# Kernel tuning notes

Hardware: AMD Instinct MI355X
Metric: run time of the kernel (lower is better)

## Reference

```python
"""Two-layer hybrid bidirectional encoder trunk.

Layer 0 (even): RMSNorm -> one combined input projection partitioned among
  mixer A (short gated depthwise width-3 centred convolution, LFM2 style) and
  mixer B (chunked gMLP spatial gating unit, 128x128 position-mixing matrix per
  head group, full matrix since non-causal); each branch multiplied by its own
  SiLU gate path; branches concatenated -> one output projection -> residual.
Layer 1 (odd): RMSNorm -> one combined input projection partitioned among
  mixer C (RWKV-7 time mixing, forward and backward scans with separate
  token-shift / decay / in-context-rate parameters, summed) and mixer D
  (FNet-style real part of the 2-D DFT over (positions, group channels) followed
  by a per-group linear map); SiLU gates; concat -> output projection -> residual.
Final RMSNorm.

Input  x: (BATCH, SEQ, D_MODEL) float32
Output  : (BATCH, SEQ, D_MODEL)
"""
import jax, jax.numpy as jnp
from jax import lax

D_MODEL = 1024
BATCH = 2
SEQ = 8192
DEPTH = 2

N_EVEN = (DEPTH + 1) // 2
N_ODD = DEPTH // 2
RMS_EPS = 1e-6
A_WIDTH = D_MODEL
CONV_WIDTH = 3
B_WIDTH = D_MODEL
B_GROUPS = 8
CHUNK = 128
SGU_LN_EPS = 1e-5
C_WIDTH = D_MODEL
C_HEAD_DIM = 64
C_HEADS = C_WIDTH // C_HEAD_DIM
DECAY_LORA = 64
AAA_LORA = 64
GN_EPS = 64e-5
RWKV_STREAM = 3 * C_WIDTH + DECAY_LORA + AAA_LORA
RWKV_SPLITS = (C_WIDTH, 2 * C_WIDTH, 3 * C_WIDTH, 3 * C_WIDTH + DECAY_LORA)
D_WIDTH = D_MODEL // 2
D_GROUPS = 4
D_GROUP_DIM = D_WIDTH // D_GROUPS
EVEN_PROJ = 4 * A_WIDTH + 3 * B_WIDTH
EVEN_SPLITS = (A_WIDTH, 2 * A_WIDTH, 3 * A_WIDTH, 4 * A_WIDTH,
               4 * A_WIDTH + B_WIDTH, 4 * A_WIDTH + 2 * B_WIDTH)
ODD_PROJ = RWKV_STREAM + C_WIDTH + 2 * D_WIDTH
ODD_SPLITS = (RWKV_STREAM, RWKV_STREAM + C_WIDTH, RWKV_STREAM + C_WIDTH + D_WIDTH)


def rms_norm(x, g):
    xf = x.astype(jnp.float32)
    y = xf * lax.rsqrt(jnp.mean(xf * xf, axis=-1, keepdims=True) + RMS_EPS)
    return (y * g.astype(jnp.float32)).astype(x.dtype)


def layer_norm(x, g, b, eps):
    xf = x.astype(jnp.float32)
    mu = jnp.mean(xf, axis=-1, keepdims=True)
    var = jnp.mean(jnp.square(xf - mu), axis=-1, keepdims=True)
    y = (xf - mu) * lax.rsqrt(var + eps)
    return (y * g + b).astype(x.dtype)


def shift_prev(p):
    pad = [(0, 0)] * (p.ndim - 2) + [(1, 0), (0, 0)]
    return jnp.pad(p, pad)[..., :-1, :]


def shift_next(p):
    pad = [(0, 0)] * (p.ndim - 2) + [(0, 1), (0, 0)]
    return jnp.pad(p, pad)[..., 1:, :]


def short_conv_branch(h, gate_b, gate_c, conv_w):
    xc = gate_c * h
    y = conv_w[0] * shift_prev(xc) + conv_w[1] * xc + conv_w[2] * shift_next(xc)
    return gate_b * y


def chunked_sgu_branch(u, v, ln_g, ln_b, w_s, b_s):
    bsz, s, c = v.shape
    vn = layer_norm(v, ln_g, ln_b, SGU_LN_EPS)
    vc = vn.reshape(bsz, s // CHUNK, CHUNK, B_GROUPS, c // B_GROUPS)
    mixed = jnp.einsum('gij,bnjgd->bnigd', w_s, vc) + b_s.T[:, :, None]
    return u * mixed.reshape(bsz, s, c)


def wkv7_step(state, inp):
    r, w, k, v, a, b = inp
    sa = jnp.einsum('...ij,...j->...i', state, a)
    state = (state * w[..., None, :] + sa[..., :, None] * b[..., None, :]
             + v[..., :, None] * k[..., None, :])
    y = jnp.einsum('...ij,...j->...i', state, r)
    return state, y


def rwkv7_bidir_branch(p, mu, w0, w2, a0, a2, k_k, k_a, r_k, lnx_g, lnx_b):
    dtype = p.dtype
    bsz, s, _ = p.shape
    pf = p.astype(jnp.float32)
    shifted = jnp.stack([shift_prev(pf), shift_next(pf)])
    q = pf[None] + mu[:, None, None, :] * (shifted - pf[None])
    r, k, v, wd, ad = jnp.split(q, RWKV_SPLITS, axis=-1)
    z_w = w0[:, None, None, :] + jnp.einsum('dbsl,dlc->dbsc', jnp.tanh(wd), w2)
    decay = jnp.exp(-jnp.exp(-jax.nn.softplus(-z_w) - 0.5))
    a = jax.nn.sigmoid(a0[:, None, None, :] + jnp.einsum('dbsl,dlc->dbsc', ad, a2))
    heads = lambda t: t.reshape(t.shape[:3] + (C_HEADS, C_HEAD_DIM))
    kk = heads(k * k_k)
    kk = kk * lax.rsqrt(jnp.maximum(jnp.sum(kk * kk, axis=-1, keepdims=True), 1e-12))
    k = k * (1.0 + (a - 1.0) * k_a)
    r, k, v, decay, a = heads(r), heads(k), heads(v), heads(decay), heads(a)

    def to_scan(t):
        t = jnp.stack([t[0], jnp.flip(t[1], axis=1)])
        return jnp.moveaxis(t, 2, 0)

    init = jnp.zeros((2, bsz, C_HEADS, C_HEAD_DIM, C_HEAD_DIM), jnp.float32)
    xs = (to_scan(r), to_scan(decay), to_scan(k), to_scan(v), to_scan(-kk), to_scan(kk * a))
    _, y = lax.scan(wkv7_step, init, xs)
    y = jnp.moveaxis(y, 0, 2)
    y_sum = y[0] + jnp.flip(y[1], axis=1)
    out = layer_norm(y_sum, lnx_g.reshape(C_HEADS, C_HEAD_DIM),
                     lnx_b.reshape(C_HEADS, C_HEAD_DIM), GN_EPS)
    bonus = jnp.sum(r * k * r_k, axis=-1, keepdims=True) * v
    out = out + bonus[0] + bonus[1]
    return out.reshape(bsz, s, C_WIDTH).astype(dtype)


def fourier_branch(f, w_f):
    bsz, s, c = f.shape
    fg = f.reshape(bsz, s, D_GROUPS, D_GROUP_DIM).astype(jnp.float32)
    spec = jnp.fft.fft2(fg, axes=(1, 3), norm="ortho").real.astype(f.dtype)
    y = jnp.einsum('bsgd,gde->bsge', spec, w_f)
    return y.reshape(bsz, s, c)


def even_layer(h, w_in, conv_w, sgu_ln_g, sgu_ln_b, sgu_w, sgu_b, w_out):
    p = jnp.einsum('bsd,de->bse', h, w_in)
    xa, ba, ca, za, ub, vb, zb = jnp.split(p, EVEN_SPLITS, axis=-1)
    ya = short_conv_branch(xa, ba, ca, conv_w) * jax.nn.silu(za)
    yb = chunked_sgu_branch(ub, vb, sgu_ln_g, sgu_ln_b, sgu_w, sgu_b) * jax.nn.silu(zb)
    return jnp.einsum('bse,ed->bsd', jnp.concatenate([ya, yb], axis=-1), w_out)


def odd_layer(h, w_in, mu, w0, w2, a0, a2, k_k, k_a, r_k, lnx_g, lnx_b, fnet_w, w_out):
    p = jnp.einsum('bsd,de->bse', h, w_in)
    pc, zc, fd, zd = jnp.split(p, ODD_SPLITS, axis=-1)
    yc = rwkv7_bidir_branch(pc, mu, w0, w2, a0, a2, k_k, k_a, r_k, lnx_g, lnx_b) * jax.nn.silu(zc)
    yd = fourier_branch(fd, fnet_w) * jax.nn.silu(zd)
    return jnp.einsum('bse,ed->bsd', jnp.concatenate([yc, yd], axis=-1), w_out)


def setup_inputs(seed: int = 0) -> dict:
    key = jax.random.key(seed)
    ks = iter(jax.random.split(key, 32))
    nrm = lambda shape, scale: scale * jax.random.normal(next(ks), shape, jnp.float32)
    NE, NO = N_EVEN, N_ODD
    return {
        "x": nrm((BATCH, SEQ, D_MODEL), 1.0),
        "e_norm_g": 1.0 + nrm((NE, D_MODEL), 0.02),
        "e_w_in": nrm((NE, D_MODEL, EVEN_PROJ), D_MODEL ** -0.5),
        "e_conv_w": nrm((NE, CONV_WIDTH, A_WIDTH), CONV_WIDTH ** -0.5),
        "e_sgu_ln_g": 1.0 + nrm((NE, B_WIDTH), 0.02),
        "e_sgu_ln_b": nrm((NE, B_WIDTH), 0.02),
        "e_sgu_w": nrm((NE, B_GROUPS, CHUNK, CHUNK), CHUNK ** -0.5),
        "e_sgu_b": 1.0 + nrm((NE, B_GROUPS, CHUNK), 0.01),
        "e_w_out": nrm((NE, A_WIDTH + B_WIDTH, D_MODEL), (A_WIDTH + B_WIDTH) ** -0.5),
        "o_norm_g": 1.0 + nrm((NO, D_MODEL), 0.02),
        "o_w_in": nrm((NO, D_MODEL, ODD_PROJ), D_MODEL ** -0.5),
        "o_mu": jax.random.uniform(next(ks), (NO, 2, RWKV_STREAM), jnp.float32),
        "o_w0": nrm((NO, 2, C_WIDTH), 0.5),
        "o_w2": nrm((NO, 2, DECAY_LORA, C_WIDTH), 0.5 * DECAY_LORA ** -0.5),
        "o_a0": nrm((NO, 2, C_WIDTH), 0.1),
        "o_a2": nrm((NO, 2, AAA_LORA, C_WIDTH), 0.5 * AAA_LORA ** -0.5),
        "o_k_k": 0.85 + nrm((NO, C_WIDTH), 0.05),
        "o_k_a": 1.0 + nrm((NO, C_WIDTH), 0.05),
        "o_r_k": nrm((NO, C_HEADS, C_HEAD_DIM), 0.1),
        "o_lnx_g": 1.0 + nrm((NO, C_WIDTH), 0.02),
        "o_lnx_b": nrm((NO, C_WIDTH), 0.02),
        "o_fnet_w": nrm((NO, D_GROUPS, D_GROUP_DIM, D_GROUP_DIM), D_GROUP_DIM ** -0.5),
        "o_w_out": nrm((NO, C_WIDTH + D_WIDTH, D_MODEL), (C_WIDTH + D_WIDTH) ** -0.5),
        "final_norm_g": 1.0 + nrm((D_MODEL,), 0.02),
    }


def reference(x, e_norm_g, e_w_in, e_conv_w, e_sgu_ln_g, e_sgu_ln_b, e_sgu_w, e_sgu_b, e_w_out,
              o_norm_g, o_w_in, o_mu, o_w0, o_w2, o_a0, o_a2, o_k_k, o_k_a, o_r_k,
              o_lnx_g, o_lnx_b, o_fnet_w, o_w_out, final_norm_g):
    h = x
    for layer in range(DEPTH):
        i = layer // 2
        if layer % 2 == 0:
            h = h + even_layer(rms_norm(h, e_norm_g[i]), e_w_in[i], e_conv_w[i],
                               e_sgu_ln_g[i], e_sgu_ln_b[i], e_sgu_w[i], e_sgu_b[i], e_w_out[i])
        else:
            h = h + odd_layer(rms_norm(h, o_norm_g[i]), o_w_in[i], o_mu[i], o_w0[i], o_w2[i],
                              o_a0[i], o_a2[i], o_k_k[i], o_k_a[i], o_r_k[i],
                              o_lnx_g[i], o_lnx_b[i], o_fnet_w[i], o_w_out[i])
    return rms_norm(h, final_norm_g)
```

## Files before the change

kernel.hip:

```cpp
#include <hip/hip_runtime.h>
#include <hip/hip_cooperative_groups.h>
#include <cstdio>
#include <cstdint>
namespace cg = cooperative_groups;

#ifndef N_LAUNCH_MODE
#define N_LAUNCH_MODE 1
#endif

#ifndef REPMASK
#define REPMASK 0
#endif
#define LAS __attribute__((address_space(3)))
typedef _Float16 h16;
typedef _Float16 h16x8 __attribute__((ext_vector_type(8)));
typedef _Float16 h16x4 __attribute__((ext_vector_type(4)));
typedef float f32x2 __attribute__((ext_vector_type(2)));
typedef float f32x4 __attribute__((ext_vector_type(4)));
typedef float f32x16 __attribute__((ext_vector_type(16)));

constexpr int NTOK = 16384, DM = 1024, SEQ = 8192;
constexpr int LDS_MAIN = 131072;
constexpr int LDS_BYTES = LDS_MAIN + 16;
constexpr int NPHASE = 13;
constexpr size_t MiB = 1024 * 1024;
constexpr size_t WS_W1T = 0;
constexpr size_t WS_W2T = WS_W1T + (size_t)7168 * 1024 * 2;
constexpr size_t WS_W3T = WS_W2T + (size_t)1024 * 2048 * 2;
constexpr size_t WS_W4T = WS_W3T + (size_t)5376 * 1024 * 2;
constexpr size_t WS_STATS = 32 * MiB;
constexpr size_t WS_WSH = WS_STATS + 131072;
constexpr size_t WS_CWT = WS_WSH + 262144;
constexpr size_t WS_SBON = WS_CWT + 262144;
constexpr size_t WS_BAR = 35 * MiB;
constexpr size_t WS_XC = 36 * MiB, WS_G = 68 * MiB, WS_U = 100 * MiB, WS_V = 132 * MiB, WS_YCAT = 164 * MiB;
constexpr size_t WS_O1 = 36 * MiB, WS_PC = 68 * MiB, WS_ZCD = 168 * MiB, WS_FD = 216 * MiB;

namespace pg8 {
constexpr int BM = 256, BK = 64, HALF = 128, HTB = HALF * BK * 2, STAGE_BYTES = 8 * HTB, NXCD = 8, WGM = 8;
__host__ __device__ __forceinline__ int lds_byte(int r, int c) { const int st = (r >> 4) * 2 + (c >> 5), rr = r & 15, cc = c & 31, ob = rr * 64 + cc * 2; return st * 1024 + (ob ^ (((ob >> 9) & 1) << 5)); }
__host__ __device__ __forceinline__ void stage_rc(int b, int& R, int& C) { const int st = b / 1024, sb = b % 1024, swz = sb ^ (((sb >> 9) & 1) << 5); R = (st >> 1) * 16 + swz / 64; C = (st & 1) * 32 + (swz % 64) / 2; }
struct Unit { int pm, pn; };
struct Gemm { const h16* A; const h16* Bt; int M, N, K; };
struct StaticOrder {
    int nM, nN, nwg, G, c;
    __host__ __device__ void init(int M, int N, int G_, int c_) { nM = M / BM; nN = N / BM; nwg = nM * nN; G = G_; c = c_; }
    __host__ __device__ bool next(int i, Unit& u) const {
        const long L = (long)i * G + c; if (L >= nwg) return false;
        int wgid = (int)L; { const int q = nwg / NXCD, r = nwg % NXCD, xcd = wgid % NXCD, off = wgid / NXCD; wgid = (xcd < r ? xcd * (q + 1) : r * (q + 1) + (xcd - r) * q) + off; }
        const int nig = WGM * nN, gid = wgid / nig, fm = gid * WGM, gsz = (nM - fm) < WGM ? (nM - fm) : WGM;
        u.pm = fm + ((wgid % nig) % gsz); u.pn = (wgid % nig) / gsz; return true;
    }
};
template <class Epi>
__device__ __forceinline__ void gemm_phase(LAS unsigned char* lds, const Gemm g, const StaticOrder& S, const Epi& E) {
    const int tid = threadIdx.x, wid = __builtin_amdgcn_readfirstlane(tid >> 6), lane = tid & 63, wr = wid >> 2, wc = wid & 3, fr = lane & 15, fq = lane >> 4;
    const int K = g.K, nt = K / BK;
    unsigned voffA[2], voffB[2];
#pragma unroll
    for (int i = 0; i < 2; ++i) { int R, C; stage_rc(tid * 16 + i * 8192, R, C); voffA[i] = (unsigned)(R * K + C) * 2u; voffB[i] = voffA[i]; }
    const size_t kstep = (size_t)(BK * 2);
    const size_t hstep = (size_t)HALF * K * 2;
    const size_t tstep = 2 * hstep;
    const unsigned ldsw = (unsigned)wid * 1024u;
    const int aoff = lds_byte(wr * 64 + fr, fq * 8), boff = lds_byte(wc * 32 + fr, fq * 8);
#define PG8_SA(b, h) (((b) * 2 + (h)) * HTB)
#define PG8_SB(b, h) ((4 + (b) * 2 + (h)) * HTB)
#define PG8_STAGE(bufoff, gbase, voff) do { _Pragma("unroll") for (int _i = 0; _i < 2; ++_i) \
        __builtin_amdgcn_global_load_lds((const unsigned*)((const char*)(gbase) + (voff)[_i]), (LAS unsigned*)(lds + (bufoff) + ldsw + _i * 8192), 16, 0, 0); } while (0)
#define PG8_LDA(dst, b, h) do { _Pragma("unroll") for (int m = 0; m < 4; ++m) _Pragma("unroll") for (int k = 0; k < 2; ++k) dst[m][k] = *(const LAS h16x8*)(lds + PG8_SA(b, h) + aoff + m * 2048 + k * 1024); } while (0)
#define PG8_LDB(dst, b, h) do { _Pragma("unroll") for (int n = 0; n < 2; ++n) _Pragma("unroll") for (int k = 0; k < 2; ++k) dst[n][k] = *(const LAS h16x8*)(lds + PG8_SB(b, h) + boff + n * 2048 + k * 1024); } while (0)
#define PG8_MMA(ai, bj, At, Bt) do { __builtin_amdgcn_s_setprio(1); _Pragma("unroll") for (int m = 0; m < 4; ++m) _Pragma("unroll") for (int n = 0; n < 2; ++n) _Pragma("unroll") for (int k = 0; k < 2; ++k) \
        acc[ai][bj][m][n] = __builtin_amdgcn_mfma_f32_16x16x32_f16(Bt[n][k], At[m][k], acc[ai][bj][m][n], 0, 0, 0); __builtin_amdgcn_s_setprio(0); } while (0)
#define PG8_WAIT_V(n) asm volatile("s_waitcnt vmcnt(" #n ")" ::: "memory")
#define PG8_WAIT_L(n) asm volatile("s_waitcnt lgkmcnt(" #n ")" ::: "memory")
#define PG8_BAR __builtin_amdgcn_s_barrier()
#define PG8_SCHED __builtin_amdgcn_sched_barrier(0)
    Unit cur, nxt; int ui = 0;
    if (!S.next(0, cur)) return;
    f32x4 acc[2][2][4][2];
#pragma unroll
    for (int a = 0; a < 2; ++a)
#pragma unroll
        for (int b = 0; b < 2; ++b)
#pragma unroll
            for (int m = 0; m < 4; ++m)
#pragma unroll
                for (int n = 0; n < 2; ++n) acc[a][b][m][n] = (f32x4){0.f, 0.f, 0.f, 0.f};
// ... 337 lines not shown
        const h16x8 xp = tp < SEQ - 1 ? *(const h16x8*)(XC + (size_t)(t + 1) * 1024 + c8) : zero;
        const h16x8 gg = *(const h16x8*)(G + (size_t)t * 1024 + c8);
        h16x8 o;
#pragma unroll
        for (int e = 0; e < 8; ++e) { const float y = cw[c8 + e] * (float)xm[e] + cw[1024 + c8 + e] * (float)x0[e] + cw[2048 + c8 + e] * (float)xp[e]; o[e] = (h16)(y * (float)gg[e]); }
        *(h16x8*)(YC + (size_t)t * 2048 + c8) = o;
    }
    const float* ST = (const float*)(p.ws + WS_STATS); const h16* WSH = (const h16*)(p.ws + WS_WSH);
    const float* lng = p.in[4]; const float* lnb = p.in[5]; const float* bs = p.in[7];
    LAS h16* vnT = (LAS h16*)lds;
    for (int it = blockIdx.x; it < 1024; it += gridDim.x) {
        const int g = it & 7, bn = it >> 3, t0 = bn * 128;
        __syncthreads();
#pragma unroll
        for (int q = 0; q < 4; ++q) { const int pc = tid + 512 * q, j = pc >> 4, d8 = (pc & 15) * 8;
            const h16x8 v = *(const h16x8*)(V + (size_t)(t0 + j) * 1024 + g * 128 + d8);
            const float mu = ST[2 * (t0 + j)], rs = ST[2 * (t0 + j) + 1];
#pragma unroll
            for (int e = 0; e < 8; ++e) vnT[(d8 + e) * 136 + j] = (h16)(((float)v[e] - mu) * rs * lng[g * 128 + d8 + e] + lnb[g * 128 + d8 + e]); }
        __syncthreads();
        const int itile = wave >> 1, dt0 = (wave & 1) * 2;
        f32x16 acc0, acc1;
#pragma unroll
        for (int e = 0; e < 16; ++e) { acc0[e] = 0.f; acc1[e] = 0.f; }
        const h16* Arow = WSH + ((size_t)g * 128 + itile * 32 + (lane & 31)) * 128 + 8 * (lane >> 5);
        const LAS h16* B0p = vnT + (dt0 * 32 + (lane & 31)) * 136 + 8 * (lane >> 5);
        const LAS h16* B1p = B0p + 32 * 136;
#pragma unroll
        for (int ks = 0; ks < 8; ++ks) {
            const h16x8 a = *(const h16x8*)(Arow + 16 * ks);
            const h16x8 b0 = *(const LAS h16x8*)(B0p + 16 * ks), b1 = *(const LAS h16x8*)(B1p + 16 * ks);
            acc0 = __builtin_amdgcn_mfma_f32_32x32x16_f16(a, b0, acc0, 0, 0, 0);
            acc1 = __builtin_amdgcn_mfma_f32_32x32x16_f16(a, b1, acc1, 0, 0, 0);
        }
#pragma unroll
        for (int r = 0; r < 16; ++r) { const int i = itile * 32 + (r & 3) + 8 * (r >> 2) + 4 * (lane >> 5); const size_t t = (size_t)(t0 + i);
            const float bias = bs[g * 128 + i];
            const int d0 = g * 128 + dt0 * 32 + (lane & 31);
            YC[t * 2048 + 1024 + d0] = (h16)((acc0[r] + bias) * (float)U[t * 1024 + d0]);
            YC[t * 2048 + 1024 + d0 + 32] = (h16)((acc1[r] + bias) * (float)U[t * 1024 + d0 + 32]); }
    }
}

__device__ __forceinline__ void phase_norm1(const Params& p) {
    const int tid = threadIdx.x, lane = tid & 63, wave = tid >> 6;
    const int gw = blockIdx.x * 8 + wave, NGW = gridDim.x * 8;
    const h16* O1 = (const h16*)(p.ws + WS_O1); h16* H1 = (h16*)p.out;
    for (int r = gw; r < NTOK; r += NGW) rms_row_f16(p.in[0] + (size_t)r * DM, O1 + (size_t)r * DM, p.in[9], H1 + (size_t)r * DM, lane);
}

__device__ __forceinline__ void phase_fft(const Params& p, LAS unsigned char* lds) {
    const int tid = threadIdx.x;
    const h16* FD = (const h16*)(p.ws + WS_FD);
    h16* SPr = (h16*)((unsigned char*)p.out + 32 * MiB); h16* SPi = (h16*)((unsigned char*)p.out + 48 * MiB);
    LAS f32x2* X0 = (LAS f32x2*)lds; LAS f32x2* X1 = X0 + 8192;
    for (int it = blockIdx.x; it < 256; it += gridDim.x) {
        const int b = it >> 7, c0 = 4 * (it & 127);
        __syncthreads();
        for (int t = tid; t < SEQ; t += 512) { const h16x4 v = *(const h16x4*)(FD + (size_t)(b * SEQ + t) * 512 + c0);
            X0[t] = (f32x2){(float)v[0], (float)v[1]}; X1[t] = (f32x2){(float)v[2], (float)v[3]}; }
        __syncthreads();
        for (int s = 0; s < 13; ++s) {
            const int half = 4096 >> s;
#pragma unroll 2
            for (int j = tid; j < 4096; j += 512) {
                const int pos = j & (half - 1), grp = j >> (12 - s), i0 = (grp << (13 - s)) + pos, i1 = i0 + half;
                const float fr = (float)(pos << s) * (1.f / 8192.f);
                const float c = __builtin_amdgcn_cosf(fr), sn = __builtin_amdgcn_sinf(fr);
                { const f32x2 a = X0[i0], bb = X0[i1]; const f32x2 d = a - bb; X0[i0] = a + bb; X0[i1] = (f32x2){d[0] * c + d[1] * sn, d[1] * c - d[0] * sn}; }
                { const f32x2 a = X1[i0], bb = X1[i1]; const f32x2 d = a - bb; X1[i0] = a + bb; X1[i1] = (f32x2){d[0] * c + d[1] * sn, d[1] * c - d[0] * sn}; }
            }
            __syncthreads();
        }
        const float sc = 0.5f * 0.011048543456039806f;
        for (int k = tid; k < SEQ; k += 512) {
            const int ra = __brev((unsigned)k) >> 19, rb = __brev((unsigned)((SEQ - k) & (SEQ - 1))) >> 19;
            const f32x2 za = X0[ra], zb = X0[rb], ya = X1[ra], yb = X1[rb];
            h16x4 orr, oi;
            orr[0] = (h16)((za[0] + zb[0]) * sc); oi[0] = (h16)((za[1] - zb[1]) * sc);
            orr[1] = (h16)((za[1] + zb[1]) * sc); oi[1] = (h16)((zb[0] - za[0]) * sc);
            orr[2] = (h16)((ya[0] + yb[0]) * sc); oi[2] = (h16)((ya[1] - yb[1]) * sc);
            orr[3] = (h16)((ya[1] + yb[1]) * sc); oi[3] = (h16)((yb[0] - ya[0]) * sc);
            *(h16x4*)(SPr + (size_t)(b * SEQ + k) * 512 + c0) = orr; *(h16x4*)(SPi + (size_t)(b * SEQ + k) * 512 + c0) = oi;
        }
    }
}

__device__ __forceinline__ void phase_fnet_out(const Params& p) {
    const int tid = threadIdx.x, lane = tid & 63, wave = tid >> 6;
    const int gw = blockIdx.x * 8 + wave, NGW = gridDim.x * 8;
    const h16* SPr = (const h16*)((const unsigned char*)p.out + 32 * MiB); const h16* SPi = (const h16*)((const unsigned char*)p.out + 48 * MiB);
    const h16* CWT = (const h16*)(p.ws + WS_CWT); h16* ZCD = (h16*)(p.ws + WS_ZCD);
    for (int w = gw; w < 8192; w += NGW) {
        const int et = w & 3, g = (w >> 2) & 3, tt = w >> 4;
        const size_t trow = (size_t)(tt * 32 + (lane & 31));
        const h16* Ar = SPr + trow * 512 + g * 128 + 8 * (lane >> 5); const h16* Ai = SPi + trow * 512 + g * 128 + 8 * (lane >> 5);
        const h16* Bp = CWT + ((size_t)(g * 128 + et * 32 + (lane & 31))) * 256 + 8 * (lane >> 5);
        f32x16 acc;
#pragma unroll
        for (int e = 0; e < 16; ++e) acc[e] = 0.f;
#pragma unroll
        for (int ks = 0; ks < 8; ++ks) acc = __builtin_amdgcn_mfma_f32_32x32x16_f16(*(const h16x8*)(Ar + 16 * ks), *(const h16x8*)(Bp + 16 * ks), acc, 0, 0, 0);
#pragma unroll
        for (int ks = 0; ks < 8; ++ks) acc = __builtin_amdgcn_mfma_f32_32x32x16_f16(*(const h16x8*)(Ai + 16 * ks), *(const h16x8*)(Bp + 128 + 16 * ks), acc, 0, 0, 0);
#pragma unroll
        for (int r = 0; r < 16; ++r) { const size_t t = (size_t)(tt * 32 + (r & 3) + 8 * (r >> 2) + 4 * (lane >> 5));
            h16* zp = ZCD + t * 1536 + 1024 + g * 128 + et * 32 + (lane & 31);
            *zp = (h16)(acc[r] * silu_f((float)*zp)); }
    }
}

#define LDS_BAR() do { asm volatile("s_waitcnt lgkmcnt(0)" ::: "memory"); __builtin_amdgcn_s_barrier(); asm volatile("" ::: "memory"); } while (0)
#define LDS_WAIT() asm volatile("s_waitcnt lgkmcnt(0)" ::: "memory")
__device__ __forceinline__ void phase_scan(const Params& p, LAS unsigned char* lds) {
    const int tid = threadIdx.x, lane = tid & 63, wave = tid >> 6;
    const h16* PC = (const h16*)(p.ws + WS_PC);
    LAS h16* w2T = (LAS h16*)lds;
    LAS h16* a2T = w2T + 64 * 72;
    LAS unsigned char* priv = lds + 18432 + (wave & 3) * 4096;
    constexpr int SET_F = 5 * 2048 + 512;
    LAS float* OPS = (LAS float*)(lds + 18432 + 16384);
    LAS float* sYb = OPS + 2 * SET_F;
    for (int item = blockIdx.x; item < 256; item += gridDim.x) {
        const int xcd = item & 7, slot = item >> 3, gidx = xcd * 8 + (slot >> 2), q = slot & 3;
        const int dir = gidx >> 5, b = (gidx >> 4) & 1, h = gidx & 15;
        h16* Yd = (h16*)((unsigned char*)p.out + (size_t)dir * 32 * MiB);
        float* SB = (float*)(p.ws + WS_SBON) + (size_t)dir * NTOK * 16;
        const float* mu = p.in[11] + dir * 3200; const float* w0 = p.in[12] + dir * 1024 + 64 * h; const float* w2 = p.in[13] + (size_t)dir * 65536 + 64 * h;
        const float* a0 = p.in[14] + dir * 1024 + 64 * h; const float* a2 = p.in[15] + (size_t)dir * 65536 + 64 * h;
        const float* kkw = p.in[16] + 64 * h; const float* kaw = p.in[17] + 64 * h; const float* rkw = p.in[18] + 64 * h;
        __syncthreads();
        for (int i = tid; i < 4096; i += 512) { const int l = i >> 6, c = i & 63; w2T[c * 72 + l] = (h16)w2[l * 1024 + c]; a2T[c * 72 + l] = (h16)a2[l * 1024 + c]; }
        const int pw_ = wave & 3, s_sub = lane >> 3, c8 = (lane & 7) * 8, s_l = 8 * pw_ + s_sub;
        f32x2 S01 = {0.f, 0.f}, S23 = {0.f, 0.f};
        const int srow = 4 * (wave & 3) + (lane >> 4), j0 = 4 * (lane & 15);
        const h16x8 z8 = {0, 0, 0, 0, 0, 0, 0, 0};
        h16x8 pr, pk, pv, pw, pa, qr_, qk_, qv_, qw_, qa_;
#define SCAN_LOAD(chn) do { const int sg_ = (chn) * 32 + s_l; const int t_ = dir ? (SEQ - 1 - sg_) : sg_; \
            const size_t rowc_ = (size_t)(b * SEQ + t_) * 3200; const size_t rowp_ = (size_t)(b * SEQ + (dir ? t_ + 1 : t_ - 1)) * 3200; const bool hp_ = sg_ > 0; \
            pr = *(const h16x8*)(PC + rowc_ + 64 * h + c8); pk = *(const h16x8*)(PC + rowc_ + 1024 + 64 * h + c8); pv = *(const h16x8*)(PC + rowc_ + 2048 + 64 * h + c8); \
            pw = *(const h16x8*)(PC + rowc_ + 3072 + c8); pa = *(const h16x8*)(PC + rowc_ + 3136 + c8); \
            qr_ = hp_ ? *(const h16x8*)(PC + rowp_ + 64 * h + c8) : z8; qk_ = hp_ ? *(const h16x8*)(PC + rowp_ + 1024 + 64 * h + c8) : z8; qv_ = hp_ ? *(const h16x8*)(PC + rowp_ + 2048 + 64 * h + c8) : z8; \
            qw_ = hp_ ? *(const h16x8*)(PC + rowp_ + 3072 + c8) : z8; qa_ = hp_ ? *(const h16x8*)(PC + rowp_ + 3136 + c8) : z8; } while (0)
#define SCAN_YSTORE(chn) do { const int sg_ = (chn) * 32 + s_l; const int t_ = dir ? (SEQ - 1 - sg_) : sg_; \
            const f32x2 y2_ = *(const LAS f32x2*)(sYb + ((chn) & 1) * 512 + s_l * 16 + 2 * (lane & 7)); \
            typedef _Float16 h16x2_ __attribute__((ext_vector_type(2))); h16x2_ o_; o_[0] = (h16)y2_[0]; o_[1] = (h16)y2_[1]; \
            *(h16x2_*)(Yd + (size_t)(b * SEQ + t_) * 1024 + 64 * h + 16 * q + 2 * (lane & 7)) = o_; } while (0)
        if (wave >= 4) SCAN_LOAD(0);
        __syncthreads();
        for (int n = -1; n < SEQ / 32; ++n) {
            if (wave < 4) {
                if (n >= 0) {
                    const LAS float* sR = OPS + (n & 1) * SET_F; const LAS float* sW = sR + 2048; const LAS float* sK = sW + 2048; const LAS float* sA = sK + 2048; const LAS float* sB = sA + 2048; const LAS float* sV = sB + 2048;
                    LAS float* sY = sYb + (n & 1) * 512;
                    f32x4 a_ = *(const LAS f32x4*)(sA + j0), w_ = *(const LAS f32x4*)(sW + j0), b_ = *(const LAS f32x4*)(sB + j0);
                    f32x4 k_ = *(const LAS f32x4*)(sK + j0), r_ = *(const LAS f32x4*)(sR + j0);
                    float v = sV[srow];
                    f32x4 rp = r_;
#pragma unroll 4
                    for (int s = 0; s < 32; ++s) {
                        const int sn = (s + 1) & 31;
                        const f32x4 a_n = *(const LAS f32x4*)(sA + sn * 64 + j0), w_n = *(const LAS f32x4*)(sW + sn * 64 + j0), b_n = *(const LAS f32x4*)(sB + sn * 64 + j0);
                        const f32x4 k_n = *(const LAS f32x4*)(sK + sn * 64 + j0), r_n = *(const LAS f32x4*)(sR + sn * 64 + j0);
                        const float v_n = sV[sn * 16 + srow];
                        const f32x2 vv = {v, v};
                        f32x2 pp = S01 * (f32x2){a_[0], a_[1]}; pp = S23 * (f32x2){a_[2], a_[3]} + pp;
                        f32x2 yy = S01 * (f32x2){rp[0], rp[1]}; yy = S23 * (f32x2){rp[2], rp[3]} + yy;
                        float sa = pp[0] + pp[1], y = yy[0] + yy[1];
                        sa += dpp_f<0xB1>(sa); y += dpp_f<0xB1>(y);
                        sa += dpp_f<0x4E>(sa); y += dpp_f<0x4E>(y);
                        sa += dpp_f<0x141>(sa); y += dpp_f<0x141>(y);
                        sa += dpp_f<0x140>(sa); y += dpp_f<0x140>(y);
                        sY[((s - 1) & 31) * 16 + srow] = y;
                        const f32x2 sv = {sa, sa};
                        S01 = S01 * (f32x2){w_[0], w_[1]} + vv * (f32x2){k_[0], k_[1]};
                        S23 = S23 * (f32x2){w_[2], w_[3]} + vv * (f32x2){k_[2], k_[3]};
                        S01 = sv * (f32x2){b_[0], b_[1]} + S01;
                        S23 = sv * (f32x2){b_[2], b_[3]} + S23;
                        rp = r_;
                        a_ = a_n; w_ = w_n; b_ = b_n; k_ = k_n; r_ = r_n; v = v_n;
                    }
                    { f32x2 yy = S01 * (f32x2){rp[0], rp[1]}; yy = S23 * (f32x2){rp[2], rp[3]} + yy; sY[31 * 16 + srow] = red16(yy[0] + yy[1]); }
                }
            } else {
                if (n + 1 < SEQ / 32) {
                    const int cn = n + 1;
                    const int sg = cn * 32 + s_l; const int t = dir ? (SEQ - 1 - sg) : sg;
                    float qr[8], qk[8], qv[8];
                    LAS h16* TWp = (LAS h16*)priv; LAS h16* QAp = TWp + 8 * 72;
                    { h16x8 tw8, qa8;
#pragma unroll
                      for (int e = 0; e < 8; ++e) {
                        const float r0 = (float)pr[e], k0 = (float)pk[e], v0 = (float)pv[e], wd0 = (float)pw[e], ad0 = (float)pa[e];
                        qr[e] = r0 + mu[64 * h + c8 + e] * ((float)qr_[e] - r0); qk[e] = k0 + mu[1024 + 64 * h + c8 + e] * ((float)qk_[e] - k0); qv[e] = v0 + mu[2048 + 64 * h + c8 + e] * ((float)qv_[e] - v0);
                        tw8[e] = (h16)tanh_f(wd0 + mu[3072 + c8 + e] * ((float)qw_[e] - wd0)); qa8[e] = (h16)(ad0 + mu[3136 + c8 + e] * ((float)qa_[e] - ad0)); }
                      *(LAS h16x8*)(TWp + s_sub * 72 + c8) = tw8; *(LAS h16x8*)(QAp + s_sub * 72 + c8) = qa8; }
                    if (cn + 1 < SEQ / 32) SCAN_LOAD(cn + 1);
                    LDS_WAIT();
                    f32x4 accw[4], acca[4];
#pragma unroll
                    for (int ct = 0; ct < 4; ++ct) { accw[ct] = (f32x4){0.f, 0.f, 0.f, 0.f}; acca[ct] = (f32x4){0.f, 0.f, 0.f, 0.f}; }
#pragma unroll
                    for (int ks = 0; ks < 2; ++ks) {
                        const h16x8 atw = *(const LAS h16x8*)(TWp + (lane & 7) * 72 + 32 * ks + 8 * (lane >> 4));
                        const h16x8 aqa = *(const LAS h16x8*)(QAp + (lane & 7) * 72 + 32 * ks + 8 * (lane >> 4));
#pragma unroll
                        for (int ct = 0; ct < 4; ++ct) {
                            const h16x8 bw = *(const LAS h16x8*)(w2T + (16 * ct + (lane & 15)) * 72 + 32 * ks + 8 * (lane >> 4));
                            const h16x8 ba = *(const LAS h16x8*)(a2T + (16 * ct + (lane & 15)) * 72 + 32 * ks + 8 * (lane >> 4));
                            accw[ct] = __builtin_amdgcn_mfma_f32_16x16x32_f16(atw, bw, accw[ct], 0, 0, 0);
                            acca[ct] = __builtin_amdgcn_mfma_f32_16x16x32_f16(aqa, ba, acca[ct], 0, 0, 0);
                        }
                    }
                    LDS_WAIT();
                    { LAS float* Zd = (LAS float*)priv + (lane >> 5) * 512 + (4 * ((lane >> 4) & 1)) * 64 + (lane & 15);
#pragma unroll
                      for (int ct = 0; ct < 4; ++ct)
#pragma unroll
                          for (int r = 0; r < 4; ++r) Zd[r * 64 + 16 * ct] = (lane < 32) ? accw[ct][r] : acca[ct][r]; }
                    LDS_WAIT();
                    const LAS float* Zw = (const LAS float*)priv + s_sub * 64 + c8; const LAS float* Za = Zw + 512;
                    const f32x4 zw0 = *(const LAS f32x4*)Zw, zw1 = *(const LAS f32x4*)(Zw + 4), za0 = *(const LAS f32x4*)Za, za1 = *(const LAS f32x4*)(Za + 4);
                    LDS_WAIT();
                    float kk[8], av_[8], kn = 0.f, sbn = 0.f, kp[8], dec[8];
#pragma unroll
                    for (int e = 0; e < 8; ++e) { const float zw = (e < 4 ? zw0[e & 3] : zw1[e & 3]) + w0[c8 + e], za = (e < 4 ? za0[e & 3] : za1[e & 3]) + a0[c8 + e];
                        dec[e] = __expf(-0.6065306597126334f * sigmoid_f(zw)); av_[e] = sigmoid_f(za);
                        kk[e] = qk[e] * kkw[c8 + e]; kn += kk[e] * kk[e]; kp[e] = qk[e] * (1.f + (av_[e] - 1.f) * kaw[c8 + e]); sbn += qr[e] * kp[e] * rkw[c8 + e]; }
                    kn = red8(kn); sbn = red8(sbn);
                    const float inv = rsqrtf(fmaxf(kn, 1e-12f));
                    LAS float* dR = OPS + (cn & 1) * SET_F + s_l * 64 + c8;
#pragma unroll
                    for (int hf = 0; hf < 2; ++hf) { f32x4 oR, oW, oK, oA, oB;
#pragma unroll
                        for (int e = 0; e < 4; ++e) { const int g = 4 * hf + e; const float kn_ = kk[g] * inv; oR[e] = qr[g]; oW[e] = dec[g]; oK[e] = kp[g]; oA[e] = -kn_; oB[e] = kn_ * av_[g]; }
                        *(LAS f32x4*)(dR + 4 * hf) = oR; *(LAS f32x4*)(dR + 2048 + 4 * hf) = oW; *(LAS f32x4*)(dR + 4096 + 4 * hf) = oK; *(LAS f32x4*)(dR + 6144 + 4 * hf) = oA; *(LAS f32x4*)(dR + 8192 + 4 * hf) = oB; }
                    if ((c8 >> 4) == q) { LAS float* dV = OPS + (cn & 1) * SET_F + 10240 + s_l * 16 + (c8 & 15);
                        *(LAS f32x4*)dV = (f32x4){qv[0], qv[1], qv[2], qv[3]}; *(LAS f32x4*)(dV + 4) = (f32x4){qv[4], qv[5], qv[6], qv[7]}; }
                    if (q == 0 && (lane & 7) == 0) SB[(size_t)(b * SEQ + t) * 16 + h] = sbn;
                }
                if (n >= 1) SCAN_YSTORE(n - 1);
            }
            LDS_BAR();
        }
        if (wave >= 4) SCAN_YSTORE(SEQ / 32 - 1);
#undef SCAN_LOAD
#undef SCAN_YSTORE
    }
}

__device__ __forceinline__ void phase_post(const Params& p) {
    const int tid = threadIdx.x;
    const h16* Y0 = (const h16*)p.out; const h16* Y1 = (const h16*)((const unsigned char*)p.out + 32 * MiB);
    const h16* PC = (const h16*)(p.ws + WS_PC); h16* ZCD = (h16*)(p.ws + WS_ZCD);
    const float* SB0 = (const float*)(p.ws + WS_SBON); const float* SB1 = SB0 + (size_t)NTOK * 16;
    const float* mu0 = p.in[11] + 2048; const float* mu1 = p.in[11] + 3200 + 2048;
    const float* lg = p.in[19]; const float* lb = p.in[20];
    const int gt = blockIdx.x * 512 + tid, NGT = gridDim.x * 512;
    for (int idx = gt; idx < NTOK * 256; idx += NGT) {
        const int t = idx >> 8, c = (idx & 255) * 4, hh = c >> 6, tp = t & (SEQ - 1);
        const h16x4 y0 = *(const h16x4*)(Y0 + (size_t)t * 1024 + c), y1 = *(const h16x4*)(Y1 + (size_t)t * 1024 + c);
        float y[4], s = 0.f;
#pragma unroll
        for (int e = 0; e < 4; ++e) { y[e] = (float)y0[e] + (float)y1[e]; s += y[e]; }
        const float mean = red16(s) * (1.f / 64.f); float q = 0.f;
#pragma unroll
        for (int e = 0; e < 4; ++e) { y[e] -= mean; q += y[e] * y[e]; }
        const float rs = rsqrtf(red16(q) * (1.f / 64.f) + 64e-5f);
        const h16x4 z4 = {0, 0, 0, 0};
        const h16x4 v0 = *(const h16x4*)(PC + (size_t)t * 3200 + 2048 + c);
        const h16x4 vm = tp > 0 ? *(const h16x4*)(PC + (size_t)(t - 1) * 3200 + 2048 + c) : z4;
        const h16x4 vp = tp < SEQ - 1 ? *(const h16x4*)(PC + (size_t)(t + 1) * 3200 + 2048 + c) : z4;
        const float s0 = SB0[(size_t)t * 16 + hh], s1 = SB1[(size_t)t * 16 + hh];
        const h16x4 zc = *(const h16x4*)(ZCD + (size_t)t * 1536 + c);
        h16x4 o;
#pragma unroll
        for (int e = 0; e < 4; ++e) { const float vv = (float)v0[e];
            const float vd0 = vv + mu0[c + e] * ((float)vm[e] - vv), vd1 = vv + mu1[c + e] * ((float)vp[e] - vv);
            const float val = y[e] * rs * lg[c + e] + lb[c + e] + s0 * vd0 + s1 * vd1;
            o[e] = (h16)(val * silu_f((float)zc[e])); }
        *(h16x4*)(ZCD + (size_t)t * 1536 + c) = o;
    }
}

__device__ __forceinline__ void phase_final(const Params& p) {
    const int tid = threadIdx.x, lane = tid & 63, wave = tid >> 6;
    const int gw = blockIdx.x * 8 + wave, NGW = gridDim.x * 8;
    const float* g = p.in[23];
    for (int r = gw; r < NTOK; r += NGW) {
        float* xr = p.out + (size_t)r * DM; f32x4 v[4]; float ss = 0.f;
#pragma unroll
        for (int j = 0; j < 4; ++j) { v[j] = *(const f32x4*)(xr + 4 * lane + 256 * j); ss += v[j][0] * v[j][0] + v[j][1] * v[j][1] + v[j][2] * v[j][2] + v[j][3] * v[j][3]; }
        const float rs = rsqrtf(wave_sum(ss) * (1.f / 1024.f) + 1e-6f);
#pragma unroll
        for (int j = 0; j < 4; ++j) { const f32x4 gg = *(const f32x4*)(g + 4 * lane + 256 * j); f32x4 o = v[j] * rs; o = o * gg; *(f32x4*)(xr + 4 * lane + 256 * j) = o; }
    }
}

__global__ void __launch_bounds__(512, 2) mega(Params p) {
    extern __shared__ __attribute__((aligned(16))) unsigned char smem[];
    LAS unsigned char* lds = (LAS unsigned char*)smem;
    cg::grid_group grid = cg::this_grid();
    unsigned char* ws = p.ws;
    const int lo = p.ph_lo, hi = p.ph_hi;
#define IN(k) (lo <= (k) && (k) < hi)
    volatile LAS unsigned* bst = (volatile LAS unsigned*)(lds + LDS_MAIN);
    if (threadIdx.x < 4) bst[threadIdx.x] = 0u;
    __syncthreads();
    const XcdBarrier bar = xcd_barrier_post((unsigned*)(ws + WS_BAR), bst);
    if (hi > 1000) grid.sync();
#define SEAM(k) do { if (IN(k) && IN((k) + 1)) { xcd_barrier(bar); if ((REPMASK >> 13) & 1) xcd_barrier(bar); } } while (0)
    if (IN(0)) for (int rep_ = 0; rep_ <= ((REPMASK >> 0) & 1); ++rep_) { phase0(p, lds); } SEAM(0);
    if (IN(1)) for (int rep_ = 0; rep_ <= ((REPMASK >> 1) & 1); ++rep_) { pg8::Gemm g{(const h16*)p.out, (const h16*)(ws + WS_W1T), NTOK, 7168, 1024}; pg8::StaticOrder S; S.init(NTOK, 7168, gridDim.x, blockIdx.x);
                 Epi1 E{(h16*)(ws + WS_XC), (h16*)(ws + WS_G), (h16*)(ws + WS_U), (h16*)(ws + WS_V)}; pg8::gemm_phase<Epi1>(lds, g, S, E); } SEAM(1);
    if (IN(2)) for (int rep_ = 0; rep_ <= ((REPMASK >> 2) & 1); ++rep_) { phase_stats(p); } SEAM(2);
    if (IN(3)) for (int rep_ = 0; rep_ <= ((REPMASK >> 3) & 1); ++rep_) { phase_mix0(p, lds); } SEAM(3);
    if (IN(4)) for (int rep_ = 0; rep_ <= ((REPMASK >> 4) & 1); ++rep_) { pg8::Gemm g{(const h16*)(ws + WS_YCAT), (const h16*)(ws + WS_W2T), NTOK, 1024, 2048}; pg8::StaticOrder S; S.init(NTOK, 1024, gridDim.x, blockIdx.x);
                 Epi2 E{(h16*)(ws + WS_O1)}; pg8::gemm_phase<Epi2>(lds, g, S, E); } SEAM(4);
    if (IN(5)) for (int rep_ = 0; rep_ <= ((REPMASK >> 5) & 1); ++rep_) { phase_norm1(p); } SEAM(5);
    if (IN(6)) for (int rep_ = 0; rep_ <= ((REPMASK >> 6) & 1); ++rep_) { pg8::Gemm g{(const h16*)p.out, (const h16*)(ws + WS_W3T), NTOK, 5376, 1024}; pg8::StaticOrder S; S.init(NTOK, 5376, gridDim.x, blockIdx.x);
                 Epi3 E{(h16*)(ws + WS_PC), (h16*)(ws + WS_ZCD), (h16*)(ws + WS_FD)}; pg8::gemm_phase<Epi3>(lds, g, S, E); } SEAM(6);
    if (IN(7)) for (int rep_ = 0; rep_ <= ((REPMASK >> 7) & 1); ++rep_) { phase_fft(p, lds); } SEAM(7);
    if (IN(8)) for (int rep_ = 0; rep_ <= ((REPMASK >> 8) & 1); ++rep_) { phase_fnet_out(p); } SEAM(8);
    if (IN(9)) for (int rep_ = 0; rep_ <= ((REPMASK >> 9) & 1); ++rep_) { phase_scan(p, lds); } SEAM(9);
    if (IN(10)) for (int rep_ = 0; rep_ <= ((REPMASK >> 10) & 1); ++rep_) { phase_post(p); } SEAM(10);
    if (IN(11)) for (int rep_ = 0; rep_ <= ((REPMASK >> 11) & 1); ++rep_) { pg8::Gemm g{(const h16*)(ws + WS_ZCD), (const h16*)(ws + WS_W4T), NTOK, 1024, 1536}; pg8::StaticOrder S; S.init(NTOK, 1024, gridDim.x, blockIdx.x);
                  Epi4 E{p.in[0], (const h16*)(ws + WS_O1), p.out}; pg8::gemm_phase<Epi4>(lds, g, S, E); } SEAM(11);
    if (IN(12)) for (int rep_ = 0; rep_ <= ((REPMASK >> 12) & 1); ++rep_) { phase_final(p); }
}

extern "C" void kernel_launch(void* const* d_in, const int* in_sizes, int n_in, void* d_out, int out_size, void* d_ws, size_t ws_size, hipStream_t stream) {
    static int grid = 0;
    if (grid == 0) {
        int dev = 0, cus = 0, per_cu = 0;
        hipGetDevice(&dev);
        hipDeviceGetAttribute(&cus, hipDeviceAttributeMultiprocessorCount, dev);
        if (hipFuncSetAttribute((const void*)mega, hipFuncAttributeMaxDynamicSharedMemorySize, LDS_BYTES) != hipSuccess) fprintf(stderr, "kernel_launch: hipFuncSetAttribute failed\n");
        hipOccupancyMaxActiveBlocksPerMultiprocessor(&per_cu, (const void*)mega, 512, LDS_BYTES);
        if (per_cu < 1) { fprintf(stderr, "kernel_launch: occupancy query says %d blocks per CU\n", per_cu); per_cu = 1; }
        (void)hipGetLastError();
        grid = cus;
        if (grid < 64) grid = 64;
    }
    if (hipMemsetAsync((unsigned char*)d_ws + WS_BAR, 0, XCD_BAR_WORDS * 4, stream) != hipSuccess) fprintf(stderr, "kernel_launch: memset of the barrier words failed\n");
    Params p{};
    for (int i = 0; i < 24; ++i) p.in[i] = (const float*)d_in[i];
    p.out = (float*)d_out; p.ws = (unsigned char*)d_ws;
#if N_LAUNCH_MODE == 1
    p.ph_lo = 0; p.ph_hi = NPHASE;
    void* args[] = {&p};
    hipError_t e = hipLaunchCooperativeKernel((const void*)mega, dim3(grid), dim3(512), args, LDS_BYTES, stream);
    if (e != hipSuccess) fprintf(stderr, "kernel_launch: cooperative launch failed: %s (grid %d)\n", hipGetErrorString(e), grid);
#else
    for (int ph = 0; ph < NPHASE; ++ph) { p.ph_lo = ph; p.ph_hi = ph + 1; hipLaunchKernelGGL(mega, dim3(grid), dim3(512), LDS_BYTES, stream, p); }
#endif
}
```

Baseline: 2.023 ms.

## Reorder FFT/scan/FNet phases to drop grid barriers and tune RWKV scan inner loop

Moves the spectral scratch buffers from the output tensor into the workspace, then reorders the phases so the FFT and the RWKV scan run back to back, and the FNet output GEMM and post phase run back to back, without a grid barrier inside each pair. This removes two grid-wide barriers. Inside the scan, the per-head mu and LoRA constants are hoisted into registers and the token-shift mixing is done in packed fp16. V is stored transposed so a wave reads a whole chunk with vector loads, and the scan waves get raised scheduling priority. The fp16 mixing lowers precision slightly, and dropping the barriers depends on the phases not sharing data.

```diff
diff --git a/kernel.hip b/kernel.hip
--- a/kernel.hip
+++ b/kernel.hip
@@ -34,6 +34,7 @@
 constexpr size_t WS_SBON = WS_CWT + 262144;
 constexpr size_t WS_BAR = 35 * MiB;
 constexpr size_t WS_XC = 36 * MiB, WS_G = 68 * MiB, WS_U = 100 * MiB, WS_V = 132 * MiB, WS_YCAT = 164 * MiB;
+constexpr size_t WS_SPR = 0, WS_SPI = 232 * MiB;
 constexpr size_t WS_O1 = 36 * MiB, WS_PC = 68 * MiB, WS_ZCD = 168 * MiB, WS_FD = 216 * MiB;
 
 namespace pg8 {
@@ -477,7 +478,7 @@
 __device__ __forceinline__ void phase_fft(const Params& p, LAS unsigned char* lds) {
     const int tid = threadIdx.x;
     const h16* FD = (const h16*)(p.ws + WS_FD);
-    h16* SPr = (h16*)((unsigned char*)p.out + 32 * MiB); h16* SPi = (h16*)((unsigned char*)p.out + 48 * MiB);
+    h16* SPr = (h16*)(p.ws + WS_SPR); h16* SPi = (h16*)(p.ws + WS_SPI);
     LAS f32x2* X0 = (LAS f32x2*)lds; LAS f32x2* X1 = X0 + 8192;
     for (int it = blockIdx.x; it < 256; it += gridDim.x) {
         const int b = it >> 7, c0 = 4 * (it & 127);
@@ -514,7 +515,7 @@
 __device__ __forceinline__ void phase_fnet_out(const Params& p) {
     const int tid = threadIdx.x, lane = tid & 63, wave = tid >> 6;
     const int gw = blockIdx.x * 8 + wave, NGW = gridDim.x * 8;
-    const h16* SPr = (const h16*)((const unsigned char*)p.out + 32 * MiB); const h16* SPi = (const h16*)((const unsigned char*)p.out + 48 * MiB);
+    const h16* SPr = (const h16*)(p.ws + WS_SPR); const h16* SPi = (const h16*)(p.ws + WS_SPI);
     const h16* CWT = (const h16*)(p.ws + WS_CWT); h16* ZCD = (h16*)(p.ws + WS_ZCD);
     for (int w = gw; w < 8192; w += NGW) {
         const int et = w & 3, g = (w >> 2) & 3, tt = w >> 4;
@@ -557,6 +558,10 @@
         __syncthreads();
         for (int i = tid; i < 4096; i += 512) { const int l = i >> 6, c = i & 63; w2T[c * 72 + l] = (h16)w2[l * 1024 + c]; a2T[c * 72 + l] = (h16)a2[l * 1024 + c]; }
         const int pw_ = wave & 3, s_sub = lane >> 3, c8 = (lane & 7) * 8, s_l = 8 * pw_ + s_sub;
+        h16x8 mu_r8, mu_k8, mu_v8, mu_w8, mu_a8; float w0r[8], a0r[8], kkr[8], kar[8], rkr[8];
+#pragma unroll
+        for (int e = 0; e < 8; ++e) { mu_r8[e] = (h16)mu[64 * h + c8 + e]; mu_k8[e] = (h16)mu[1024 + 64 * h + c8 + e]; mu_v8[e] = (h16)mu[2048 + 64 * h + c8 + e]; mu_w8[e] = (h16)mu[3072 + c8 + e]; mu_a8[e] = (h16)mu[3136 + c8 + e];
+            w0r[e] = w0[c8 + e]; a0r[e] = a0[c8 + e]; kkr[e] = kkw[c8 + e]; kar[e] = kaw[c8 + e]; rkr[e] = rkw[c8 + e]; }
         f32x2 S01 = {0.f, 0.f}, S23 = {0.f, 0.f};
         const int srow = 4 * (wave & 3) + (lane >> 4), j0 = 4 * (lane & 15);
         const h16x8 z8 = {0, 0, 0, 0, 0, 0, 0, 0};
@@ -576,36 +581,49 @@
         for (int n = -1; n < SEQ / 32; ++n) {
             if (wave < 4) {
                 if (n >= 0) {
-                    const LAS float* sR = OPS + (n & 1) * SET_F; const LAS float* sW = sR + 2048; const LAS float* sK = sW + 2048; const LAS float* sA = sK + 2048; const LAS float* sB = sA + 2048; const LAS float* sV = sB + 2048;
+                    __builtin_amdgcn_s_setprio(3);
+                    const LAS float* sR = OPS + (n & 1) * SET_F + j0; const LAS float* sW = sR + 2048; const LAS float* sK = sW + 2048; const LAS float* sA = sK + 2048; const LAS float* sB = sA + 2048; const LAS float* sV = OPS + (n & 1) * SET_F + 10240;
                     LAS float* sY = sYb + (n & 1) * 512;
-                    f32x4 a_ = *(const LAS f32x4*)(sA + j0), w_ = *(const LAS f32x4*)(sW + j0), b_ = *(const LAS f32x4*)(sB + j0);
-                    f32x4 k_ = *(const LAS f32x4*)(sK + j0), r_ = *(const LAS f32x4*)(sR + j0);
-                    float v = sV[srow];
+                    f32x4 a_ = *(const LAS f32x4*)(sA), w_ = *(const LAS f32x4*)(sW), b_ = *(const LAS f32x4*)(sB);
+                    f32x4 k_ = *(const LAS f32x4*)(sK), r_ = *(const LAS f32x4*)(sR);
+                    f32x4 vq[4];
+#pragma unroll
+                    for (int u = 0; u < 4; ++u) vq[u] = *(const LAS f32x4*)(sV + srow * 32 + 4 * u);
                     f32x4 rp = r_;
-#pragma unroll 4
-                    for (int s = 0; s < 32; ++s) {
-                        const int sn = (s + 1) & 31;
-                        const f32x4 a_n = *(const LAS f32x4*)(sA + sn * 64 + j0), w_n = *(const LAS f32x4*)(sW + sn * 64 + j0), b_n = *(const LAS f32x4*)(sB + sn * 64 + j0);
-                        const f32x4 k_n = *(const LAS f32x4*)(sK + sn * 64 + j0), r_n = *(const LAS f32x4*)(sR + sn * 64 + j0);
-                        const float v_n = sV[sn * 16 + srow];
-                        const f32x2 vv = {v, v};
-                        f32x2 pp = S01 * (f32x2){a_[0], a_[1]}; pp = S23 * (f32x2){a_[2], a_[3]} + pp;
-                        f32x2 yy = S01 * (f32x2){rp[0], rp[1]}; yy = S23 * (f32x2){rp[2], rp[3]} + yy;
-                        float sa = pp[0] + pp[1], y = yy[0] + yy[1];
-                        sa += dpp_f<0xB1>(sa); y += dpp_f<0xB1>(y);
-                        sa += dpp_f<0x4E>(sa); y += dpp_f<0x4E>(y);
-                        sa += dpp_f<0x141>(sa); y += dpp_f<0x141>(y);
-                        sa += dpp_f<0x140>(sa); y += dpp_f<0x140>(y);
-                        sY[((s - 1) & 31) * 16 + srow] = y;
-                        const f32x2 sv = {sa, sa};
-                        S01 = S01 * (f32x2){w_[0], w_[1]} + vv * (f32x2){k_[0], k_[1]};
-                        S23 = S23 * (f32x2){w_[2], w_[3]} + vv * (f32x2){k_[2], k_[3]};
-                        S01 = sv * (f32x2){b_[0], b_[1]} + S01;
-                        S23 = sv * (f32x2){b_[2], b_[3]} + S23;
-                        rp = r_;
-                        a_ = a_n; w_ = w_n; b_ = b_n; k_ = k_n; r_ = r_n; v = v_n;
+#pragma unroll
+                    for (int hb = 0; hb < 2; ++hb) {
+                        f32x4 vn[4];
+#pragma unroll
+                        for (int u = 0; u < 4; ++u) vn[u] = *(const LAS f32x4*)(sV + srow * 32 + ((16 * (hb + 1)) & 31) + 4 * u);
+#pragma unroll
+                        for (int u16 = 0; u16 < 16; ++u16) {
+                            const int s = 16 * hb + u16;
+                            const int sn = (s + 1) & 31;
+                            const f32x4 a_n = *(const LAS f32x4*)(sA + sn * 64), w_n = *(const LAS f32x4*)(sW + sn * 64), b_n = *(const LAS f32x4*)(sB + sn * 64);
+                            const f32x4 k_n = *(const LAS f32x4*)(sK + sn * 64), r_n = *(const LAS f32x4*)(sR + sn * 64);
+                            const float v = vq[u16 >> 2][u16 & 3];
+                            const f32x2 vv = {v, v};
+                            f32x2 pp = S01 * (f32x2){a_[0], a_[1]}; pp = S23 * (f32x2){a_[2], a_[3]} + pp;
+                            f32x2 yy = S01 * (f32x2){rp[0], rp[1]}; yy = S23 * (f32x2){rp[2], rp[3]} + yy;
+                            float sa = pp[0] + pp[1], y = yy[0] + yy[1];
+                            sa += dpp_f<0xB1>(sa); y += dpp_f<0xB1>(y);
+                            sa += dpp_f<0x4E>(sa); y += dpp_f<0x4E>(y);
+                            sa += dpp_f<0x141>(sa); y += dpp_f<0x141>(y);
+                            sa += dpp_f<0x140>(sa); y += dpp_f<0x140>(y);
+                            sY[((s - 1) & 31) * 16 + srow] = y;
+                            const f32x2 sv = {sa, sa};
+                            S01 = S01 * (f32x2){w_[0], w_[1]} + vv * (f32x2){k_[0], k_[1]};
+                            S23 = S23 * (f32x2){w_[2], w_[3]} + vv * (f32x2){k_[2], k_[3]};
+                            S01 = sv * (f32x2){b_[0], b_[1]} + S01;
+                            S23 = sv * (f32x2){b_[2], b_[3]} + S23;
+                            rp = r_;
+                            a_ = a_n; w_ = w_n; b_ = b_n; k_ = k_n; r_ = r_n;
+                        }
+#pragma unroll
+                        for (int u = 0; u < 4; ++u) vq[u] = vn[u];
                     }
                     { f32x2 yy = S01 * (f32x2){rp[0], rp[1]}; yy = S23 * (f32x2){rp[2], rp[3]} + yy; sY[31 * 16 + srow] = red16(yy[0] + yy[1]); }
+                    __builtin_amdgcn_s_setprio(0);
                 }
             } else {
                 if (n + 1 < SEQ / 32) {
@@ -613,13 +631,12 @@
                     const int sg = cn * 32 + s_l; const int t = dir ? (SEQ - 1 - sg) : sg;
                     float qr[8], qk[8], qv[8];
                     LAS h16* TWp = (LAS h16*)priv; LAS h16* QAp = TWp + 8 * 72;
-                    { h16x8 tw8, qa8;
-#pragma unroll
-                      for (int e = 0; e < 8; ++e) {
-                        const float r0 = (float)pr[e], k0 = (float)pk[e], v0 = (float)pv[e], wd0 = (float)pw[e], ad0 = (float)pa[e];
-                        qr[e] = r0 + mu[64 * h + c8 + e] * ((float)qr_[e] - r0); qk[e] = k0 + mu[1024 + 64 * h + c8 + e] * ((float)qk_[e] - k0); qv[e] = v0 + mu[2048 + 64 * h + c8 + e] * ((float)qv_[e] - v0);
-                        tw8[e] = (h16)tanh_f(wd0 + mu[3072 + c8 + e] * ((float)qw_[e] - wd0)); qa8[e] = (h16)(ad0 + mu[3136 + c8 + e] * ((float)qa_[e] - ad0)); }
-                      *(LAS h16x8*)(TWp + s_sub * 72 + c8) = tw8; *(LAS h16x8*)(QAp + s_sub * 72 + c8) = qa8; }
+                    { const h16x8 r8 = pr + mu_r8 * (qr_ - pr), k8 = pk + mu_k8 * (qk_ - pk), v8 = pv + mu_v8 * (qv_ - pv);
+                      const h16x8 w8 = pw + mu_w8 * (qw_ - pw), a8 = pa + mu_a8 * (qa_ - pa);
+                      h16x8 tw8;
+#pragma unroll
+                      for (int e = 0; e < 8; ++e) { qr[e] = (float)r8[e]; qk[e] = (float)k8[e]; qv[e] = (float)v8[e]; tw8[e] = (h16)tanh_f((float)w8[e]); }
+                      *(LAS h16x8*)(TWp + s_sub * 72 + c8) = tw8; *(LAS h16x8*)(QAp + s_sub * 72 + c8) = a8; }
                     if (cn + 1 < SEQ / 32) SCAN_LOAD(cn + 1);
                     LDS_WAIT();
                     f32x4 accw[4], acca[4];
@@ -649,9 +666,9 @@
                     LDS_WAIT();
                     float kk[8], av_[8], kn = 0.f, sbn = 0.f, kp[8], dec[8];
 #pragma unroll
-                    for (int e = 0; e < 8; ++e) { const float zw = (e < 4 ? zw0[e & 3] : zw1[e & 3]) + w0[c8 + e], za = (e < 4 ? za0[e & 3] : za1[e & 3]) + a0[c8 + e];
+                    for (int e = 0; e < 8; ++e) { const float zw = (e < 4 ? zw0[e & 3] : zw1[e & 3]) + w0r[e], za = (e < 4 ? za0[e & 3] : za1[e & 3]) + a0r[e];
                         dec[e] = __expf(-0.6065306597126334f * sigmoid_f(zw)); av_[e] = sigmoid_f(za);
-                        kk[e] = qk[e] * kkw[c8 + e]; kn += kk[e] * kk[e]; kp[e] = qk[e] * (1.f + (av_[e] - 1.f) * kaw[c8 + e]); sbn += qr[e] * kp[e] * rkw[c8 + e]; }
+                        kk[e] = qk[e] * kkr[e]; kn += kk[e] * kk[e]; kp[e] = qk[e] * (1.f + (av_[e] - 1.f) * kar[e]); sbn += qr[e] * kp[e] * rkr[e]; }
                     kn = red8(kn); sbn = red8(sbn);
                     const float inv = rsqrtf(fmaxf(kn, 1e-12f));
                     LAS float* dR = OPS + (cn & 1) * SET_F + s_l * 64 + c8;
@@ -660,8 +677,9 @@
 #pragma unroll
                         for (int e = 0; e < 4; ++e) { const int g = 4 * hf + e; const float kn_ = kk[g] * inv; oR[e] = qr[g]; oW[e] = dec[g]; oK[e] = kp[g]; oA[e] = -kn_; oB[e] = kn_ * av_[g]; }
                         *(LAS f32x4*)(dR + 4 * hf) = oR; *(LAS f32x4*)(dR + 2048 + 4 * hf) = oW; *(LAS f32x4*)(dR + 4096 + 4 * hf) = oK; *(LAS f32x4*)(dR + 6144 + 4 * hf) = oA; *(LAS f32x4*)(dR + 8192 + 4 * hf) = oB; }
-                    if ((c8 >> 4) == q) { LAS float* dV = OPS + (cn & 1) * SET_F + 10240 + s_l * 16 + (c8 & 15);
-                        *(LAS f32x4*)dV = (f32x4){qv[0], qv[1], qv[2], qv[3]}; *(LAS f32x4*)(dV + 4) = (f32x4){qv[4], qv[5], qv[6], qv[7]}; }
+                    if ((c8 >> 4) == q) { LAS float* dV = OPS + (cn & 1) * SET_F + 10240 + (c8 & 15) * 32 + s_l;
+#pragma unroll
+                        for (int e = 0; e < 8; ++e) dV[e * 32] = qv[e]; }
                     if (q == 0 && (lane & 7) == 0) SB[(size_t)(b * SEQ + t) * 16 + h] = sbn;
                 }
                 if (n >= 1) SCAN_YSTORE(n - 1);
@@ -745,9 +763,9 @@
     if (IN(5)) for (int rep_ = 0; rep_ <= ((REPMASK >> 5) & 1); ++rep_) { phase_norm1(p); } SEAM(5);
     if (IN(6)) for (int rep_ = 0; rep_ <= ((REPMASK >> 6) & 1); ++rep_) { pg8::Gemm g{(const h16*)p.out, (const h16*)(ws + WS_W3T), NTOK, 5376, 1024}; pg8::StaticOrder S; S.init(NTOK, 5376, gridDim.x, blockIdx.x);
                  Epi3 E{(h16*)(ws + WS_PC), (h16*)(ws + WS_ZCD), (h16*)(ws + WS_FD)}; pg8::gemm_phase<Epi3>(lds, g, S, E); } SEAM(6);
-    if (IN(7)) for (int rep_ = 0; rep_ <= ((REPMASK >> 7) & 1); ++rep_) { phase_fft(p, lds); } SEAM(7);
-    if (IN(8)) for (int rep_ = 0; rep_ <= ((REPMASK >> 8) & 1); ++rep_) { phase_fnet_out(p); } SEAM(8);
-    if (IN(9)) for (int rep_ = 0; rep_ <= ((REPMASK >> 9) & 1); ++rep_) { phase_scan(p, lds); } SEAM(9);
+    if (IN(7)) for (int rep_ = 0; rep_ <= ((REPMASK >> 7) & 1); ++rep_) { phase_fft(p, lds); }
+    if (IN(8)) for (int rep_ = 0; rep_ <= ((REPMASK >> 8) & 1); ++rep_) { phase_scan(p, lds); } SEAM(8);
+    if (IN(9)) for (int rep_ = 0; rep_ <= ((REPMASK >> 9) & 1); ++rep_) { phase_fnet_out(p); }
     if (IN(10)) for (int rep_ = 0; rep_ <= ((REPMASK >> 10) & 1); ++rep_) { phase_post(p); } SEAM(10);
     if (IN(11)) for (int rep_ = 0; rep_ <= ((REPMASK >> 11) & 1); ++rep_) { pg8::Gemm g{(const h16*)(ws + WS_ZCD), (const h16*)(ws + WS_W4T), NTOK, 1024, 1536}; pg8::StaticOrder S; S.init(NTOK, 1024, gridDim.x, blockIdx.x);
                   Epi4 E{p.in[0], (const h16*)(ws + WS_O1), p.out}; pg8::gemm_phase<Epi4>(lds, g, S, E); } SEAM(11);
```

Result: faster. 1.846 ms (-8.8%).
